# Performance work log

Hardware: AMD Instinct MI355X
Metric: run time of the kernel (lower is better)

Reference implementation:

```python
"""Hybrid parallel-branch decoder trunk (2 layers) with three causal token mixers.

Each layer: h = RMSNorm(x); one combined input projection h @ w_in whose columns are
partitioned into
  mixer A (chunked gMLP spatial gating): u, v, z_A          (3 x 512)
  mixer B (short gated conv):            x_B, B, C, z_B     (4 x 512)
  mixer C (multi-scale causal pooling):  x_C, z_C           (2 x 512)
  merge gates (one per branch):          g_A, g_B, g_C      (3 x 1024)
Each branch output is multiplied by SiLU(z_branch), projected to D_MODEL by its own
matrix, the three projections are merged by per-channel sigmoid gates, then one
output projection and a plain residual add. One final RMSNorm.

Inputs:  x (BATCH, SEQ, D_MODEL) float32, per-layer parameters stacked on a leading
DEPTH axis, final norm gain (D_MODEL,).
Output:  (BATCH, SEQ, D_MODEL).
"""
import jax, jax.numpy as jnp
from jax import lax
import numpy as np

D_MODEL = 1024
BATCH = 2
SEQ = 8192
DEPTH = 2

CHUNK = 128
A_GROUPS = 8
A_WIDTH = 512
A_HEAD = A_WIDTH // A_GROUPS
B_WIDTH = 512
CONV_WIDTH = 3
C_WIDTH = 512
POOL_WINDOWS = (2, 4, 8, 16)
C_GROUP = C_WIDTH // len(POOL_WINDOWS)
IN_TOTAL = 3 * A_WIDTH + 4 * B_WIDTH + 2 * C_WIDTH + 3 * D_MODEL
RMS_EPS = 1e-6
LN_EPS = 1e-5


def _rmsnorm(x, g):
    xf = x.astype(jnp.float32)
    y = xf * lax.rsqrt(jnp.mean(xf * xf, axis=-1, keepdims=True) + RMS_EPS)
    return (y * g.astype(jnp.float32)).astype(x.dtype)


def _layernorm(x, g, b):
    xf = x.astype(jnp.float32)
    mu = jnp.mean(xf, axis=-1, keepdims=True)
    xc = xf - mu
    var = jnp.mean(xc * xc, axis=-1, keepdims=True)
    y = xc * lax.rsqrt(var + LN_EPS)
    return (y * g.astype(jnp.float32) + b.astype(jnp.float32)).astype(x.dtype)


def _split_points():
    widths = [A_WIDTH] * 3 + [B_WIDTH] * 4 + [C_WIDTH] * 2 + [D_MODEL] * 3
    return [int(s) for s in np.cumsum(widths)[:-1]]


def _gmlp_branch(u, v, ln_g, ln_b, w_s, b_s):
    u = jax.nn.gelu(u)
    v = _layernorm(jax.nn.gelu(v), ln_g, ln_b)
    bsz, s, _ = v.shape
    vc = v.reshape(bsz, s // CHUNK, CHUNK, A_GROUPS, A_HEAD)
    causal = jnp.tril(jnp.ones((CHUNK, CHUNK), dtype=bool))
    w_m = jnp.where(causal, w_s, 0.0)
    sg = jnp.einsum('gts,bnsgc->bntgc', w_m, vc) + b_s.T[:, :, None]
    return u * sg.reshape(bsz, s, A_WIDTH)


def _shortconv_branch(xb, bg, cg, conv_w, conv_b):
    y = cg * xb
    y = lax.conv_general_dilated(
        y, conv_w[:, None, :].astype(y.dtype), window_strides=(1,),
        padding=[(CONV_WIDTH - 1, 0)], dimension_numbers=('NWC', 'WIO', 'NWC'),
        feature_group_count=B_WIDTH) + conv_b
    return bg * y


def _pool_branch(xc, w_pool, pool_scale):
    bsz, s, _ = xc.shape
    xf = xc.astype(jnp.float32).reshape(bsz, s, len(POOL_WINDOWS), C_GROUP)
    cs = jnp.cumsum(xf, axis=1)
    t_count = jnp.arange(1, s + 1, dtype=jnp.float32)
    pooled = []
    for gi, w in enumerate(POOL_WINDOWS):
        c = cs[:, :, gi]
        lag = jnp.pad(c[:, :s - w], ((0, 0), (w, 0), (0, 0)))
        cnt = jnp.minimum(t_count, float(w))[None, :, None]
        pooled.append((c - lag) / cnt)
    pooled = (jnp.stack(pooled, axis=2) - xf).astype(xc.dtype)
    y = jnp.einsum('bsgc,gcd->bsgd', pooled, w_pool).reshape(bsz, s, C_WIDTH)
    return y * pool_scale


def _hybrid_layer(x, norm_g, w_in, ln_g, ln_b, w_s, b_s, conv_w, conv_b,
                  w_pool, pool_scale, w_pa, w_pb, w_pc, w_o):
    h = _rmsnorm(x, norm_g)
    p = h @ w_in
    (u, v, z_a, x_b, b_g, c_g, z_b, x_c, z_c,
     g_a, g_b, g_c) = jnp.split(p, _split_points(), axis=-1)
    y_a = (_gmlp_branch(u, v, ln_g, ln_b, w_s, b_s) * jax.nn.silu(z_a)) @ w_pa
    y_b = (_shortconv_branch(x_b, b_g, c_g, conv_w, conv_b) * jax.nn.silu(z_b)) @ w_pb
    y_c = (_pool_branch(x_c, w_pool, pool_scale) * jax.nn.silu(z_c)) @ w_pc
    merged = (jax.nn.sigmoid(g_a) * y_a + jax.nn.sigmoid(g_b) * y_b
              + jax.nn.sigmoid(g_c) * y_c)
    return x + merged @ w_o


def setup_inputs(seed: int = 0) -> dict:
    key = jax.random.key(seed)
    ks = jax.random.split(key, 20)
    f32 = jnp.float32
    n = lambda k, shape: jax.random.normal(k, shape, dtype=f32)
    return {
        "x": n(ks[0], (BATCH, SEQ, D_MODEL)),
        "norm_g": 1.0 + 0.02 * n(ks[1], (DEPTH, D_MODEL)),
        "w_in": n(ks[2], (DEPTH, D_MODEL, IN_TOTAL)) * D_MODEL ** -0.5,
        "ln_g": 1.0 + 0.02 * n(ks[3], (DEPTH, A_WIDTH)),
        "ln_b": 0.02 * n(ks[4], (DEPTH, A_WIDTH)),
        "w_s": n(ks[5], (DEPTH, A_GROUPS, CHUNK, CHUNK)) * CHUNK ** -0.5,
        "b_s": 1.0 + 0.1 * n(ks[6], (DEPTH, A_GROUPS, CHUNK)),
        "conv_w": n(ks[7], (DEPTH, CONV_WIDTH, B_WIDTH)) * CONV_WIDTH ** -0.5,
        "conv_b": 0.02 * n(ks[8], (DEPTH, B_WIDTH)),
        "w_pool": n(ks[9], (DEPTH, len(POOL_WINDOWS), C_GROUP, C_GROUP)) * C_GROUP ** -0.5,
        "pool_scale": 1.0 + 0.02 * n(ks[10], (DEPTH, C_WIDTH)),
        "w_pa": n(ks[11], (DEPTH, A_WIDTH, D_MODEL)) * A_WIDTH ** -0.5,
        "w_pb": n(ks[12], (DEPTH, B_WIDTH, D_MODEL)) * B_WIDTH ** -0.5,
        "w_pc": n(ks[13], (DEPTH, C_WIDTH, D_MODEL)) * C_WIDTH ** -0.5,
        "w_o": n(ks[14], (DEPTH, D_MODEL, D_MODEL)) * D_MODEL ** -0.5,
        "final_g": 1.0 + 0.02 * n(ks[15], (D_MODEL,)),
    }


def reference(x, norm_g, w_in, ln_g, ln_b, w_s, b_s, conv_w, conv_b, w_pool,
              pool_scale, w_pa, w_pb, w_pc, w_o, final_g):
    for l in range(DEPTH):
        x = _hybrid_layer(x, norm_g[l], w_in[l], ln_g[l], ln_b[l], w_s[l], b_s[l],
                          conv_w[l], conv_b[l], w_pool[l], pool_scale[l],
                          w_pa[l], w_pb[l], w_pc[l], w_o[l])
    return _rmsnorm(x, final_g)
```

## Files before the change

kernel.hip:

```cpp
#include <hip/hip_runtime.h>
#include <cstdio>
#include <cstdint>


#define P1_WGM 2
#define GAS __attribute__((address_space(1)))
#define LAS __attribute__((address_space(3)))
typedef unsigned short bf16_t;
typedef short bf16x8 __attribute__((ext_vector_type(8)));
typedef float f32x4 __attribute__((ext_vector_type(4)));
typedef float f32x2 __attribute__((ext_vector_type(2)));
typedef unsigned u32x4 __attribute__((ext_vector_type(4)));
typedef unsigned u32x2 __attribute__((ext_vector_type(2)));

constexpr int SEQ = 8192, D = 1024, M = 2 * SEQ, DEPTH = 2;
constexpr int IN_TOTAL = 7680;
constexpr int NMIX = 4608;
constexpr int PITCH = NMIX + D;
constexpr int XB_COL = NMIX;
constexpr int C_U = 0, C_ZB = 512, C_ZC = 1024, C_V = 1536, C_ZA = 2048, C_XB = 2560, C_BG = 3072, C_CG = 3584, C_XC = 4096;
constexpr int C_S = 1536, C_MERGED = 1536;
constexpr int K3 = 1536;
constexpr float RMS_EPS = 1e-6f, LN_EPS = 1e-5f;

// ... 14 lines not shown
constexpr size_t GATE_GROUP_BYTES = 8 * MiB, GATE_PLANE_BYTES = 2 * MiB;
constexpr size_t WS_END = WS_WG8 + (size_t)DEPTH * 3 * D * D;
static_assert(WS_END <= 256 * MiB, "workspace map");

constexpr int NWAVES = 8;
constexpr int RING_BYTES = 131072;
constexpr int WAVE_LDS = 17920;
constexpr int LDSCTL_OFF = 143360, MISC_OFF = LDSCTL_OFF + 320;
constexpr int LDS_BYTES = 147456;

#define RLX_AGENT __ATOMIC_RELAXED, __HIP_MEMORY_SCOPE_AGENT
#define LDS_WAIT() asm volatile("s_waitcnt lgkmcnt(0)" ::: "memory")
#define VM_WAIT() asm volatile("s_waitcnt vmcnt(0)" ::: "memory")

__device__ __forceinline__ unsigned cvt_pk_bf16(float lo, float hi) { unsigned r; asm volatile("v_cvt_pk_bf16_f32 %0, %1, %2" : "=v"(r) : "v"(lo), "v"(hi)); return r; }
__device__ __forceinline__ unsigned pk4_fp8(float a, float b, float c, float d) { int w = 0; w = __builtin_amdgcn_cvt_pk_fp8_f32(a, b, w, false); w = __builtin_amdgcn_cvt_pk_fp8_f32(c, d, w, true); return (unsigned)w; }
__device__ __forceinline__ float bf_lo(unsigned w) { return __builtin_bit_cast(float, w << 16); }
__device__ __forceinline__ float bf_hi(unsigned w) { return __builtin_bit_cast(float, w & 0xffff0000u); }
__device__ __forceinline__ float sigmoid_f(float x) { return __builtin_amdgcn_rcpf(1.0f + __builtin_amdgcn_exp2f(-1.4426950409f * x)); }
__device__ __forceinline__ float silu_f(float x) { return x * sigmoid_f(x); }
__device__ __forceinline__ f32x2 bf2(unsigned w) { return (f32x2){bf_lo(w), bf_hi(w)}; }
__device__ __forceinline__ f32x2 rcp2(f32x2 d) { return (f32x2){__builtin_amdgcn_rcpf(d.x), __builtin_amdgcn_rcpf(d.y)}; }
__device__ __forceinline__ f32x2 exp2_2(f32x2 t) { return (f32x2){__builtin_amdgcn_exp2f(t.x), __builtin_amdgcn_exp2f(t.y)}; }
__device__ __forceinline__ f32x2 silu2(f32x2 x) { return x * rcp2(exp2_2(x * -1.4426950409f) + 1.0f); }
__device__ __forceinline__ f32x2 gelu2(f32x2 x) { const f32x2 t = x * x * (-2.3022081981f * 0.044715f) + (-2.3022081981f); return x * rcp2(exp2_2(x * t) + 1.0f); }
__device__ __forceinline__ float gelu_tanh_f(float x) { return x * __builtin_amdgcn_rcpf(1.0f + __builtin_amdgcn_exp2f(x * __builtin_fmaf(x * x, -2.3022081981f * 0.044715f, -2.3022081981f))); }

namespace pg8 {
constexpr int BM = 256, BK = 64, HALF = 128, HTB = HALF * BK * 2, STAGE_BYTES = 8 * HTB, NXCD = 8, WGM = 8;
__host__ __device__ __forceinline__ int lds_byte(int r, int c) { const int st = (r >> 4) * 2 + (c >> 5), rr = r & 15, cc = c & 31, ob = rr * 64 + cc * 2; return st * 1024 + (ob ^ (((ob >> 9) & 1) << 5)); }
__host__ __device__ __forceinline__ void stage_rc(int b, int& R, int& C) { const int st = b / 1024, sb = b % 1024, swz = sb ^ (((sb >> 9) & 1) << 5); R = (st >> 1) * 16 + swz / 64; C = (st & 1) * 32 + (swz % 64) / 2; }
__host__ __device__ __forceinline__ int perm32(int rho) { const int n = rho >> 4, i = rho & 15; return 8 * (i >> 2) + 4 * n + (i & 3); }

struct Unit { const char* A; const char* B; int nt; int kind; int pm, pn; };

struct TileOrder {
    int nM, nN, nwg, G, c, wgm;
    __device__ void init(int M_, int N_, int G_, int c_, int wgm_ = WGM) { nM = M_ / BM; nN = N_ / BM; nwg = nM * nN; G = G_; c = c_; wgm = wgm_; }
    __device__ bool tile(int i, int& pm, int& pn) const {
        const long L = (long)i * G + c; if (L >= nwg) return false;
        int wgid = (int)L; { const int q = nwg / NXCD, r = nwg % NXCD, xcd = wgid % NXCD, off = wgid / NXCD; wgid = (xcd < r ? xcd * (q + 1) : r * (q + 1) + (xcd - r) * q) + off; }
        const int nig = wgm * nN, gid = wgid / nig, fm = gid * wgm, gsz = (nM - fm) < wgm ? (nM - fm) : wgm;
        pm = fm + ((wgid % nig) % gsz); pn = (wgid % nig) / gsz; return true;
    }
};

typedef int i32x4 __attribute__((ext_vector_type(4)));
typedef int i32x8 __attribute__((ext_vector_type(8)));
__device__ __forceinline__ i32x8 cat16(bf16x8 lo, bf16x8 hi) { const i32x4 a = __builtin_bit_cast(i32x4, lo), b = __builtin_bit_cast(i32x4, hi); return __builtin_shufflevector(a, b, 0, 1, 2, 3, 4, 5, 6, 7); }
template <class Epi, class Sched, bool ALIGN_EPI, bool FP8 = false>
__device__ __forceinline__ void gemm_phase(LAS unsigned char* lds, const unsigned lda2, const unsigned ldb2, const Sched& S, const Epi& E) {
    int tid = threadIdx.x; asm volatile("" : "+v"(tid));
    const int wid = __builtin_amdgcn_readfirstlane(tid >> 6), lane = tid & 63, wr = wid >> 2, wc = wid & 3, fr = lane & 15, fq = lane >> 4;
    unsigned voffA[2], voffB[2];
#pragma unroll
    for (int i = 0; i < 2; ++i) { int R, C; stage_rc(tid * 16 + i * 8192, R, C); const int Rb = (R & ~31) + perm32(R & 31);
        voffA[i] = (unsigned)R * lda2 + (unsigned)C * 2u; voffB[i] = (unsigned)Rb * ldb2 + (unsigned)C * 2u; }
    const size_t kstep = (size_t)(BK * 2);
    const size_t hA = (size_t)HALF * lda2, hB = (size_t)HALF * ldb2;
    const unsigned ldsw = (unsigned)wid * 1024u;
    const int aoff = lds_byte(wr * 64 + fr, fq * 8), boff = lds_byte(wc * 32 + fr, fq * 8);
#define PG8_SA(b, h) (((b) * 2 + (h)) * HTB)
#define PG8_SB(b, h) ((4 + (b) * 2 + (h)) * HTB)
#define PG8_STAGE(bufoff, gbase, voff) do { _Pragma("unroll") for (int _i = 0; _i < 2; ++_i) \
        __builtin_amdgcn_global_load_lds((const unsigned*)((const char*)(gbase) + (voff)[_i]), (LAS unsigned*)(lds + (bufoff) + ldsw + _i * 8192), 16, 0, 0); } while (0)
#define PG8_LDA(dst, b, h) do { _Pragma("unroll") for (int m = 0; m < 4; ++m) { if constexpr (FP8) dst##8[m] = cat16(*(const LAS bf16x8*)(lds + PG8_SA(b, h) + aoff + m * 2048), *(const LAS bf16x8*)(lds + PG8_SA(b, h) + aoff + m * 2048 + 1024)); \
        else { _Pragma("unroll") for (int k = 0; k < 2; ++k) dst[m][k] = *(const LAS bf16x8*)(lds + PG8_SA(b, h) + aoff + m * 2048 + k * 1024); } } } while (0)
#define PG8_LDB(dst, b, h) do { _Pragma("unroll") for (int n = 0; n < 2; ++n) { if constexpr (FP8) dst##8[n] = cat16(*(const LAS bf16x8*)(lds + PG8_SB(b, h) + boff + n * 2048), *(const LAS bf16x8*)(lds + PG8_SB(b, h) + boff + n * 2048 + 1024)); \
        else { _Pragma("unroll") for (int k = 0; k < 2; ++k) dst[n][k] = *(const LAS bf16x8*)(lds + PG8_SB(b, h) + boff + n * 2048 + k * 1024); } } } while (0)
#define PG8_MMA(ai, bj, At, Bt) do { __builtin_amdgcn_s_setprio(1); \
        if constexpr (FP8) { _Pragma("unroll") for (int m = 0; m < 4; ++m) _Pragma("unroll") for (int n = 0; n < 2; ++n) \
            asm volatile("v_mfma_scale_f32_16x16x128_f8f6f4 %0, %1, %2, %0, %3, %3 op_sel_hi:[0,0,0]" : "+v"(acc[ai][bj][m][n]) : "v"(Bt##8[n]), "v"(At##8[m]), "v"(sc8)); \
            asm volatile("s_nop 15\n\ts_nop 7" ::: "memory"); }   \
        else { _Pragma("unroll") for (int m = 0; m < 4; ++m) _Pragma("unroll") for (int n = 0; n < 2; ++n) _Pragma("unroll") for (int k = 0; k < 2; ++k) \
            acc[ai][bj][m][n] = __builtin_amdgcn_mfma_f32_16x16x32_bf16(Bt[n][k], At[m][k], acc[ai][bj][m][n], 0, 0, 0); } \
        __builtin_amdgcn_s_setprio(0); } while (0)
#define PG8_WAIT_V(n) asm volatile("s_waitcnt vmcnt(" #n ")" ::: "memory")
#define PG8_WAIT_L(n) asm volatile("s_waitcnt lgkmcnt(" #n ")" ::: "memory")
#define PG8_BAR __builtin_amdgcn_s_barrier()
#define PG8_SCHED __builtin_amdgcn_sched_barrier(0)
    Unit cur, nxt; int ui = 0;
    if (!S.next(0, cur)) return;
    f32x4 acc[2][2][4][2];
#pragma unroll
    for (int a = 0; a < 2; ++a)
#pragma unroll
        for (int b = 0; b < 2; ++b)
#pragma unroll
            for (int m = 0; m < 4; ++m)
#pragma unroll
                for (int n = 0; n < 2; ++n) acc[a][b][m][n] = (f32x4){0.f, 0.f, 0.f, 0.f};
    bf16x8 At[4][2], B0[2][2], B1[2][2]; i32x8 At8[4], B08[2], B18[2];
    int sc8 = 0x7f7f7f7f; asm volatile("" : "+v"(sc8));
    const char* cA = cur.A; const char* cB = cur.B;
    PG8_STAGE(PG8_SB(0, 0), cB, voffB); PG8_STAGE(PG8_SB(0, 1), cB + hB, voffB); PG8_STAGE(PG8_SA(0, 0), cA, voffA); PG8_STAGE(PG8_SA(0, 1), cA + hA, voffA);
    if (wr == 1) PG8_BAR;
    PG8_WAIT_V(2); PG8_BAR;
    PG8_STAGE(PG8_SB(1, 0), cB + kstep, voffB); PG8_STAGE(PG8_SA(1, 0), cA + kstep, voffA); PG8_STAGE(PG8_SB(1, 1), cB + hB + kstep, voffB);
    PG8_WAIT_V(6); PG8_BAR;
    for (;;) {
        const bool has_next = S.next(ui + 1, nxt);
        const char* nA = has_next ? nxt.A : cA; const char* nB = has_next ? nxt.B : cB;
        const int nt = cur.nt;
#pragma unroll 1
        for (int t = 0; t < nt; t += 2) {
            const bool last = (t == nt - 2);
            const char* a1 = cA + (size_t)(t + 1) * kstep;
            const char* a2 = last ? nA : cA + (size_t)(t + 2) * kstep; const char* b2 = last ? nB : cB + (size_t)(t + 2) * kstep;
            const char* a3 = a2 + kstep; const char* b3 = b2 + kstep;
            PG8_LDB(B0, 0, 0); PG8_LDB(B1, 0, 1); PG8_SCHED; PG8_LDA(At, 0, 0); PG8_STAGE(PG8_SA(1, 1), a1 + hA, voffA);
            PG8_WAIT_V(8); PG8_WAIT_L(0); PG8_BAR; PG8_MMA(0, 0, At, B0); PG8_MMA(0, 1, At, B1); PG8_BAR; PG8_SCHED;
            PG8_LDA(At, 0, 1); PG8_STAGE(PG8_SB(0, 0), b2, voffB); PG8_STAGE(PG8_SB(0, 1), b2 + hB, voffB); PG8_STAGE(PG8_SA(0, 0), a2, voffA);
            PG8_WAIT_V(8); PG8_WAIT_L(0); PG8_BAR; PG8_MMA(1, 0, At, B0); PG8_MMA(1, 1, At, B1); PG8_BAR; PG8_SCHED;
            PG8_LDB(B0, 1, 0); PG8_LDB(B1, 1, 1); PG8_SCHED; PG8_LDA(At, 1, 0); PG8_STAGE(PG8_SA(0, 1), a2 + hA, voffA);
            PG8_WAIT_V(8); PG8_WAIT_L(0); PG8_BAR; PG8_MMA(0, 0, At, B0); PG8_MMA(0, 1, At, B1); PG8_BAR; PG8_SCHED;
            PG8_LDA(At, 1, 1); PG8_STAGE(PG8_SB(1, 0), b3, voffB); PG8_STAGE(PG8_SB(1, 1), b3 + hB, voffB); PG8_STAGE(PG8_SA(1, 0), a3, voffA);
            PG8_WAIT_V(8); PG8_WAIT_L(0); PG8_BAR; PG8_MMA(1, 0, At, B0); PG8_MMA(1, 1, At, B1); PG8_BAR; PG8_SCHED;
        }
        if constexpr (ALIGN_EPI) { if (wr == 0) PG8_BAR; }
        E(acc, cur, wr, wc, fr, fq);
        if (!has_next) break;
        cur = nxt; cA = nA; cB = nB; ++ui;
        if constexpr (ALIGN_EPI) { if (wr == 1) PG8_BAR; }
    }
    PG8_WAIT_V(0);
    if constexpr (!ALIGN_EPI) { if (wr == 0) PG8_BAR; }
    PG8_BAR;
#undef PG8_SA
#undef PG8_SB
#undef PG8_STAGE
#undef PG8_LDA
#undef PG8_LDB
#undef PG8_MMA
#undef PG8_WAIT_V
#undef PG8_WAIT_L
#undef PG8_BAR
#undef PG8_SCHED
}
}

#define XB_TMO      128
#define XB_XCNT(j)  (256  + 64 * (j))
#define XB_XSUB(j)  (1280 + 64 * (j))
#define XB_XGEN(j)  (2304 + 64 * (j))
#define XB_TOP      3328
#define XB_TOPGEN   3392
#define XCD_BAR_WORDS 3456
#define XB_SPIN_CAP (1u << 18)
__device__ __forceinline__ unsigned xb_ld(unsigned* p)              { return __hip_atomic_load(p, __ATOMIC_RELAXED, __HIP_MEMORY_SCOPE_AGENT); }
__device__ __forceinline__ unsigned xb_add(unsigned* p, unsigned v) { return __hip_atomic_fetch_add(p, v, __ATOMIC_RELAXED, __HIP_MEMORY_SCOPE_AGENT); }
__device__ __forceinline__ unsigned xb_xcc_id() { return (unsigned)__builtin_amdgcn_s_getreg((3 << 11) | 20) & 0xFu; }
#define XB_SPIN(cond, bar) do { unsigned _sp = 0; while (cond) { __builtin_amdgcn_s_sleep(1); \
// ... 121 lines not shown
        bf16_t* WoT = (bf16_t*)(ws + WS_WO) + (size_t)l * D * D;
        if (r < I_IN) {
            const int kb = r / (IN_TOTAL / 32), nb = r % (IN_TOTAL / 32), k0 = 64 * kb, n0 = 32 * nb, seg = n0 / 512;
            const float* W = a.in[2] + (size_t)l * D * IN_TOTAL; const float* gs = a.in[1] + l * D;
            if (seg < 9) { const int dseg = (seg == 0) ? 0 : (seg == 1) ? 3 : (seg == 2) ? 4 : (seg == 3) ? 5 : (seg == 4) ? 6 : (seg == 5) ? 7 : (seg == 6) ? 1 : (seg == 7) ? 8 : 2;
                p0_transpose_item(W, IN_TOTAL, k0, n0, gs, Wmix + (size_t)(dseg * 512 + (n0 & 511)) * D + k0, D, scr, lane); }
            else { const int nn = n0 - NMIX;
                p0_transpose_item_fp8(W, IN_TOTAL, k0, n0, gs, WG8_SCALE, ws + WS_WG8 + (size_t)l * 3 * D * D + (size_t)nn * D + k0, D, scr, lane); }
            continue; }
        r -= I_IN;
        if (r < 3 * I_P) { const int br = r / I_P, q = r % I_P, kb = q / (D / 32), nb = q % (D / 32), k0 = 64 * kb, n0 = 32 * nb;
            const float* W = a.in[11 + br] + (size_t)l * 512 * D;
            p0_transpose_item(W, D, k0, n0, nullptr, W3 + (size_t)n0 * K3 + br * 512 + k0, K3, scr, lane); continue; }
        r -= 3 * I_P;
        { const int kb = r / (D / 32), nb = r % (D / 32), k0 = 64 * kb, n0 = 32 * nb;
          const float* W = a.in[14] + (size_t)l * D * D;
          p0_transpose_item(W, D, k0, n0, nullptr, WoT + (size_t)n0 * D + k0, D, scr, lane); }
    }
    { bf16_t* Wm = (bf16_t*)(ws + WS_WM); const float* w_s = a.in[5];
      for (int i = gw * 64 + lane; i < DEPTH * 8 * 128 * 128 / 2; i += NGW * 64) { const int e = 2 * i, s = e & 127, t = (e >> 7) & 127;
          const f32x2 v = *(const f32x2*)(w_s + e); ((unsigned*)Wm)[i] = cvt_pk_bf16(s <= t ? v.x : 0.f, s + 1 <= t ? v.y : 0.f); } }
    { bf16_t* Wp = (bf16_t*)(ws + WS_WPOOL); const float* w_pool = a.in[9]; const float* ps = a.in[10];
      for (int i = gw * 64 + lane; i < DEPTH * 4 * 128 * 128 / 2; i += NGW * 64) { const int e = 2 * i, c = e & 127, d = (e >> 7) & 127, lg = e >> 14;
          const float sc = ps[lg * 128 + d];
          ((unsigned*)Wp)[i] = cvt_pk_bf16(w_pool[(size_t)lg * 16384 + c * 128 + d] * sc, w_pool[(size_t)lg * 16384 + (c + 1) * 128 + d] * sc); } }
}

__device__ __forceinline__ float row_rstd(const float* rss, int row, int fq) {
    const f32x4 p = *(const f32x4*)(rss + (size_t)row * 16 + fq * 4);
    float s = (p.x + p.y) + (p.z + p.w); s += __shfl_xor(s, 16); s += __shfl_xor(s, 32);
    return __builtin_amdgcn_rsqf(s * (1.0f / D) + RMS_EPS);
}
__device__ __forceinline__ float rstd_of(f32x4 p) { float s = (p.x + p.y) + (p.z + p.w); s += __shfl_xor(s, 16); s += __shfl_xor(s, 32); return __builtin_amdgcn_rsqf(s * (1.0f / D) + RMS_EPS); }
#define ZERO_ACC(acc) do { _Pragma("unroll") for (int _a = 0; _a < 2; ++_a) _Pragma("unroll") for (int _b = 0; _b < 2; ++_b) _Pragma("unroll") for (int _m = 0; _m < 4; ++_m) _Pragma("unroll") for (int _n = 0; _n < 2; ++_n) acc[_a][_b][_m][_n] = (f32x4){0.f, 0.f, 0.f, 0.f}; } while (0)

struct SchedP1 {
    pg8::TileOrder T; const char* P; const char* W;
    __device__ __forceinline__ bool next(int i, pg8::Unit& u) const { int pm, pn; if (!T.tile(i, pm, pn)) return false;
        u.pm = pm; u.pn = pn; u.kind = pn >> 1; u.nt = D / 64; u.A = P + ((size_t)pm * 256 * PITCH + XB_COL) * 2; u.B = W + (size_t)pn * 256 * D * 2; return true; }
};
struct EpiP1 {
    bf16_t* P; const float* rss; float* lns;
    __device__ __forceinline__ void operator()(f32x4 (&acc)[2][2][4][2], const pg8::Unit& u, int wr, int wc, int fr, int fq) const {
        const int seg = u.kind;
        const int act = (seg == 3) ? 1 : 0;
        unsigned lrow = (unsigned)(wr * 64 + fr); asm volatile("" : "+v"(lrow));
        const unsigned lp = (lrow * PITCH + (unsigned)(wc * 32) + 8u * (unsigned)fq) * 2u;
        const unsigned lr = lrow * 64u;
        const size_t up = (size_t)u.pm * 256 * PITCH + (size_t)u.pn * 256;
        const size_t ur = (size_t)u.pm * 256 * 16;
        f32x4 pr[2][4];
#pragma unroll
        for (int ai = 0; ai < 2; ++ai)
#pragma unroll
            for (int m = 0; m < 4; ++m) pr[ai][m] = *(const f32x4*)((const char*)(rss + ur + (ai * 128 + m * 16) * 16) + (lr + 16u * fq));
#pragma unroll
        for (int ai = 0; ai < 2; ++ai)
#pragma unroll
            for (int m = 0; m < 4; ++m) {
                const float rs = rstd_of(pr[ai][m]);
                float s1 = 0.f, s2 = 0.f;
#pragma unroll
                for (int bj = 0; bj < 2; ++bj) {
                    f32x4 v0 = acc[ai][bj][m][0] * rs, v1 = acc[ai][bj][m][1] * rs;
                    if (act == 1) {
#pragma unroll
                        for (int j = 0; j < 2; ++j) { const f32x2 g0 = gelu2((f32x2){v0[2 * j], v0[2 * j + 1]}), g1 = gelu2((f32x2){v1[2 * j], v1[2 * j + 1]});
                            v0[2 * j] = g0.x; v0[2 * j + 1] = g0.y; v1[2 * j] = g1.x; v1[2 * j + 1] = g1.y; } }
                    u32x4 w; w.x = cvt_pk_bf16(v0[0], v0[1]); w.y = cvt_pk_bf16(v0[2], v0[3]); w.z = cvt_pk_bf16(v1[0], v1[1]); w.w = cvt_pk_bf16(v1[2], v1[3]);
                    *(u32x4*)((char*)(P + up + (size_t)(ai * 128 + m * 16) * PITCH + bj * 128) + lp) = w;
                    if (seg == 3) {
#pragma unroll
                        for (int q = 0; q < 4; ++q) { const float lo = bf_lo(w[q]), hi = bf_hi(w[q]); s1 += lo + hi; s2 += lo * lo + hi * hi; } }
                }
                if (seg == 3) { s1 += __shfl_xor(s1, 16); s1 += __shfl_xor(s1, 32); s2 += __shfl_xor(s2, 16); s2 += __shfl_xor(s2, 32);
                    if (fq == 0) *(f32x2*)((char*)(lns + ur + (ai * 128 + m * 16) * 16 + ((u.pn - 6) * 4 + wc) * 2) + lr) = (f32x2){s1, s2}; }
            }
        ZERO_ACC(acc);
    }
};

struct SchedG {
    int x, r, n, c0, sq; const char* A8; const char* W8;
    __device__ __forceinline__ bool next(int i, pg8::Unit& u) const { if (i >= n) return false;
        int combo, pl;
        if (i < sq) { pl = 4 * i + (r & 3); combo = c0 + (r >> 2); } else { pl = r & 7; combo = c0 + (sq ? 4 : 0) + 2 * (i - sq) + (r >> 3); }
        const int gate = combo >> 2;
        u.pm = 8 * x + pl; u.pn = combo & 3; u.kind = gate; u.nt = D / 128;
        u.A = A8 + (size_t)u.pm * 256 * D; u.B = W8 + ((size_t)gate * D + (size_t)u.pn * 256) * D; return true; }
};
struct EpiP3G {
    unsigned char* S8; size_t gstride; unsigned rowb; const float* rss;
    __device__ __forceinline__ void operator()(f32x4 (&acc)[2][2][4][2], const pg8::Unit& u, int wr, int wc, int fr, int fq) const {
        unsigned lrow = (unsigned)(wr * 64 + fr); asm volatile("" : "+v"(lrow));
        const unsigned ls = lrow * rowb + (unsigned)(wc * 32) + 8u * (unsigned)fq;
        const unsigned lr = lrow * 64u;
        unsigned char* sb = S8 + (size_t)(u.pm >> 3) * GATE_GROUP_BYTES + (size_t)u.kind * gstride + (size_t)(u.pm & 7) * 256 * rowb + (size_t)u.pn * 256;
        const size_t ur = (size_t)u.pm * 256 * 16;
        f32x4 pr[2][4];
#pragma unroll
        for (int ai = 0; ai < 2; ++ai)
#pragma unroll
            for (int m = 0; m < 4; ++m) pr[ai][m] = *(const f32x4*)((const char*)(rss + ur + (ai * 128 + m * 16) * 16) + (lr + 16u * fq));
#pragma unroll
        for (int ai = 0; ai < 2; ++ai)
#pragma unroll
            for (int m = 0; m < 4; ++m) {
                const float rs = rstd_of(pr[ai][m]) * (-1.4426950409f / WG8_SCALE);
#pragma unroll
                for (int bj = 0; bj < 2; ++bj) { const f32x4 v0 = acc[ai][bj][m][0] * rs, v1 = acc[ai][bj][m][1] * rs;
                    unsigned w0 = 0u, w1 = 0u;
#pragma unroll
                    for (int j = 0; j < 4; ++j) { w0 = __builtin_amdgcn_cvt_pk_u8_f32(__builtin_amdgcn_rcpf(__builtin_fmaf(__builtin_amdgcn_exp2f(v0[j]), 1.0f / 255.0f, 1.0f / 255.0f)), j, w0);
                                                  w1 = __builtin_amdgcn_cvt_pk_u8_f32(__builtin_amdgcn_rcpf(__builtin_fmaf(__builtin_amdgcn_exp2f(v1[j]), 1.0f / 255.0f, 1.0f / 255.0f)), j, w1); }
                    w0 |= (((w0 - 0x01010101u) & ~w0) >> 7) & 0x01010101u; w1 |= (((w1 - 0x01010101u) & ~w1) >> 7) & 0x01010101u;
                    *(u32x2*)(sb + (size_t)(ai * 128 + m * 16) * rowb + bj * 128 + ls) = (u32x2){w0, w1}; }
            }
        ZERO_ACC(acc);
    }
};
struct SchedP3Y {
    int pm, pn; const char* P; const char* W;
    __device__ __forceinline__ bool next(int i, pg8::Unit& u) const { if (i >= 3) return false;
        u.pm = pm; u.pn = pn; u.kind = i; u.nt = 512 / 64;
        u.A = P + ((size_t)pm * 256 * PITCH + (size_t)i * 512) * 2; u.B = W + ((size_t)pn * 256 * K3 + (size_t)i * 512) * 2; return true; }
};
struct EpiP3Y {
    bf16_t* P; const unsigned char* S8; size_t gstride; unsigned rowb;
    __device__ __forceinline__ void operator()(f32x4 (&acc)[2][2][4][2], const pg8::Unit& u, int wr, int wc, int fr, int fq) const {
        const int j = u.kind; const bool fin = (j == 2);
        unsigned lrow = (unsigned)(wr * 64 + fr); asm volatile("" : "+v"(lrow));
        const unsigned ls = lrow * rowb + (unsigned)(wc * 32) + 8u * (unsigned)fq;
        const unsigned lp = (lrow * PITCH + (unsigned)(wc * 32) + 8u * (unsigned)fq) * 2u;
        const unsigned char* sb = S8 + (size_t)(u.pm >> 3) * GATE_GROUP_BYTES + (size_t)(u.pm & 7) * 256 * rowb + (size_t)u.pn * 256;
        const unsigned char* pn_ = sb + (size_t)j * gstride; const unsigned char* pd_ = sb + (size_t)(fin ? 2 : j + 1) * gstride;
        bf16_t* pmg = P + (size_t)u.pm * 256 * PITCH + C_MERGED + (size_t)u.pn * 256;
#pragma unroll
        for (int ai = 0; ai < 2; ++ai)
#pragma unroll
        for (int mh = 0; mh < 2; ++mh) {
            u32x2 sn[2][2], sd[2][2];
#pragma unroll
            for (int mm = 0; mm < 2; ++mm)
#pragma unroll
                for (int bj = 0; bj < 2; ++bj) { const size_t ro = (size_t)(ai * 128 + (mh * 2 + mm) * 16) * rowb + bj * 128;
                    sn[mm][bj] = *(const u32x2*)(pn_ + ro + ls); sd[mm][bj] = *(const u32x2*)(pd_ + ro + ls); }
#pragma unroll
            for (int mm = 0; mm < 2; ++mm)
#pragma unroll
                for (int bj = 0; bj < 2; ++bj) { const int m = mh * 2 + mm;
#pragma unroll
                    for (int n = 0; n < 2; ++n) { const unsigned sdw = fin ? 0xffffffffu : sd[mm][bj][n];
#pragma unroll
                        for (int e = 0; e < 4; ++e) { const float qn = (float)((sn[mm][bj][n] >> (8 * e)) & 0xffu), qd = (float)((sdw >> (8 * e)) & 0xffu);
                            acc[ai][bj][m][n][e] *= qn * __builtin_amdgcn_rcpf(qd); } }
                    if (fin) { const f32x4 v0 = acc[ai][bj][m][0], v1 = acc[ai][bj][m][1];
                        u32x4 w; w.x = cvt_pk_bf16(v0[0], v0[1]); w.y = cvt_pk_bf16(v0[2], v0[3]); w.z = cvt_pk_bf16(v1[0], v1[1]); w.w = cvt_pk_bf16(v1[2], v1[3]);
                        *(u32x4*)((char*)(pmg + (size_t)(ai * 128 + m * 16) * PITCH + bj * 128) + lp) = w; } }
        }
    }
};

struct SchedP4 {
    pg8::TileOrder T; const char* P; const char* W;
    __device__ __forceinline__ bool next(int i, pg8::Unit& u) const { int pm, pn; if (!T.tile(i, pm, pn)) return false;
        u.pm = pm; u.pn = pn; u.kind = 0; u.nt = D / 64; u.A = P + ((size_t)pm * 256 * PITCH + C_MERGED) * 2; u.B = W + (size_t)pn * 256 * D * 2; return true; }
};
struct EpiP4 {
    bf16_t* P; float* rss_out; unsigned char* xb8;
    __device__ __forceinline__ void operator()(f32x4 (&acc)[2][2][4][2], const pg8::Unit& u, int wr, int wc, int fr, int fq) const {
        unsigned lrow = (unsigned)(wr * 64 + fr); asm volatile("" : "+v"(lrow));
        const unsigned lc = (unsigned)(wc * 32) + 8u * (unsigned)fq;
        const unsigned lp = (lrow * PITCH + lc) * 2u, lx = (lrow * D + lc) * 4u, l8 = lrow * D + lc;
        const size_t ux = (size_t)u.pm * 256 * D + (size_t)u.pn * 256;
        bf16_t* pb = P + (size_t)u.pm * 256 * PITCH + (size_t)u.pn * 256 + XB_COL;
        float* rb = rss_out + (size_t)u.pm * 256 * 16 + u.pn * 4 + wc;
#pragma unroll
        for (int ai = 0; ai < 2; ++ai)
#pragma unroll
        for (int mh = 0; mh < 2; ++mh) {
            u32x4 hv[2][2];
#pragma unroll
            for (int mm = 0; mm < 2; ++mm)
#pragma unroll
                for (int bj = 0; bj < 2; ++bj) hv[mm][bj] = *(const u32x4*)((const char*)(pb + (size_t)(ai * 128 + (mh * 2 + mm) * 16) * PITCH + bj * 128) + lp);
#pragma unroll
            for (int mm = 0; mm < 2; ++mm) {
                const int m = mh * 2 + mm; float ss = 0.f;
#pragma unroll
                for (int bj = 0; bj < 2; ++bj) { const size_t ro = (size_t)(ai * 128 + m * 16) * D + bj * 128;
                    const f32x4 v0 = (f32x4){bf_lo(hv[mm][bj].x), bf_hi(hv[mm][bj].x), bf_lo(hv[mm][bj].y), bf_hi(hv[mm][bj].y)} + acc[ai][bj][m][0], v1 = (f32x4){bf_lo(hv[mm][bj].z), bf_hi(hv[mm][bj].z), bf_lo(hv[mm][bj].w), bf_hi(hv[mm][bj].w)} + acc[ai][bj][m][1];
                    ss += (v0[0] * v0[0] + v0[1] * v0[1]) + (v0[2] * v0[2] + v0[3] * v0[3]) + (v1[0] * v1[0] + v1[1] * v1[1]) + (v1[2] * v1[2] + v1[3] * v1[3]);
                    u32x4 w; w.x = cvt_pk_bf16(v0[0], v0[1]); w.y = cvt_pk_bf16(v0[2], v0[3]); w.z = cvt_pk_bf16(v1[0], v1[1]); w.w = cvt_pk_bf16(v1[2], v1[3]);
                    *(u32x4*)((char*)(pb + (size_t)(ai * 128 + m * 16) * PITCH + bj * 128) + lp) = w;
                    *(u32x2*)((xb8 + ux + ro) + l8) = (u32x2){pk4_fp8(v0[0], v0[1], v0[2], v0[3]), pk4_fp8(v1[0], v1[1], v1[2], v1[3])};
 }
                ss += __shfl_xor(ss, 16); ss += __shfl_xor(ss, 32);
                if (fq == 0) *(float*)((char*)(rb + (ai * 128 + m * 16) * 16) + lrow * 64u) = ss;
            }
        }
        ZERO_ACC(acc);
    }
};

struct EpiP4F {

    const bf16_t* P; float* out; float* rss_out; const float* fg; unsigned* cnt; unsigned* tmo;
    __device__ __forceinline__ void operator()(f32x4 (&acc)[2][2][4][2], const pg8::Unit& u, int wr, int wc, int fr, int fq) const {
        unsigned lrow = (unsigned)(wr * 64 + fr); asm volatile("" : "+v"(lrow));
        const unsigned lc = (unsigned)(wc * 32) + 8u * (unsigned)fq;
        const unsigned lx = (lrow * D + lc) * 4u;
        const unsigned lp = (lrow * PITCH + lc) * 2u, l8 = lrow * D + lc;
        const bf16_t* pxb = P + (size_t)u.pm * 256 * PITCH + (size_t)u.pn * 256 + XB_COL;
        const size_t ux = (size_t)u.pm * 256 * D + (size_t)u.pn * 256;
        float* rb = rss_out + (size_t)u.pm * 256 * 16 + u.pn * 4 + wc;
#pragma unroll
        for (int ai = 0; ai < 2; ++ai)
#pragma unroll
        for (int mh = 0; mh < 2; ++mh) {
            f32x4 xo[2][2][2]; u32x4 hv[2][2];
#pragma unroll
            for (int mm = 0; mm < 2; ++mm)
#pragma unroll
                for (int bj = 0; bj < 2; ++bj) hv[mm][bj] = *(const u32x4*)((const char*)(pxb + (size_t)(ai * 128 + (mh * 2 + mm) * 16) * PITCH + bj * 128) + lp);
#pragma unroll
            for (int mm = 0; mm < 2; ++mm)
#pragma unroll
                for (int bj = 0; bj < 2; ++bj)
#pragma unroll
                    for (int n = 0; n < 2; ++n) xo[mm][bj][n] = (f32x4){bf_lo(hv[mm][bj][2 * n]), bf_hi(hv[mm][bj][2 * n]), bf_lo(hv[mm][bj][2 * n + 1]), bf_hi(hv[mm][bj][2 * n + 1])};
#pragma unroll
            for (int mm = 0; mm < 2; ++mm) {
                const int m = mh * 2 + mm; float ss = 0.f;
#pragma unroll
// ... 4 lines not shown
                if (fq == 0) __hip_atomic_store((float*)((char*)(rb + (ai * 128 + m * 16) * 16) + lrow * 64u), ss, __ATOMIC_RELAXED, __HIP_MEMORY_SCOPE_AGENT);
            }
        }
        asm volatile("s_waitcnt vmcnt(0)" ::: "memory");
        const int lane = (int)(threadIdx.x & 63); const int wid = wr * 4 + wc;
        unsigned* pc = cnt + 64 * u.pm;
        if (lane == 0) __hip_atomic_fetch_add(pc, 1u, __ATOMIC_RELAXED, __HIP_MEMORY_SCOPE_AGENT);
        if (wid == 0) {
            asm volatile("buffer_inv sc1" ::: "memory");
            unsigned sp = 0;
            while ((unsigned)__builtin_amdgcn_readfirstlane(__hip_atomic_load(pc, __ATOMIC_RELAXED, __HIP_MEMORY_SCOPE_AGENT)) < 32u) {
                __builtin_amdgcn_s_sleep(1);
                if ((++sp & 255u) == 0u) { if (__hip_atomic_load(tmo, __ATOMIC_RELAXED, __HIP_MEMORY_SCOPE_AGENT)) break; if (sp > (1u << 20)) { if (lane == 0) atomicAdd(tmo, 1u); break; } } }
            asm volatile("s_waitcnt vmcnt(0)" ::: "memory");
        }
        asm volatile("" ::: "memory"); __builtin_amdgcn_s_barrier(); asm volatile("" ::: "memory");
        const unsigned lr = lrow * 64u;
        const size_t ur = (size_t)u.pm * 256 * 16;
        f32x4 pr[2][4];
#pragma unroll
        for (int ai = 0; ai < 2; ++ai)
#pragma unroll
            for (int m = 0; m < 4; ++m) pr[ai][m] = *(const f32x4*)((const char*)(rss_out + ur + (ai * 128 + m * 16) * 16) + (lr + 16u * fq));
        f32x4 gv[2][2];
#pragma unroll
        for (int bj = 0; bj < 2; ++bj) { const float* gp = (const float*)((const char*)(fg + u.pn * 256 + bj * 128) + lc * 4u); gv[bj][0] = *(const f32x4*)gp; gv[bj][1] = *(const f32x4*)(gp + 4); }
#pragma unroll
        for (int ai = 0; ai < 2; ++ai)
#pragma unroll
            for (int m = 0; m < 4; ++m) { const float rs = rstd_of(pr[ai][m]);
#pragma unroll
                for (int bj = 0; bj < 2; ++bj) { float* xq = (float*)((char*)(out + ux + (size_t)(ai * 128 + m * 16) * D + bj * 128) + lx);
                    *(f32x4*)xq = acc[ai][bj][m][0] * rs * gv[bj][0]; *(f32x4*)(xq + 4) = acc[ai][bj][m][1] * rs * gv[bj][1]; } }
        ZERO_ACC(acc);
    }
};

#define LDG(T, uptr, lboff) (*(const T*)((const char*)(uptr) + (lboff)))
#define STG(T, uptr, lboff, val) (*(T*)((char*)(uptr) + (lboff)) = (val))
typedef short s16x4 __attribute__((ext_vector_type(4)));
__device__ __forceinline__ s16x4 lds_tr16(const LAS void* p) { return __builtin_amdgcn_ds_read_tr16_b64_v4i16((LAS s16x4*)p); }
template <int TH> __device__ __forceinline__ void mixer_a_body(bf16_t* P, const float* lns, const bf16_t* Wm, const float* ln_g, const float* ln_b, const float* b_s, LAS unsigned char* wl, int n, int g, int lane) {
    constexpr int SLEN = 64 * (TH + 1), NV = SLEN / 8, NKS = 2 * (TH + 1);
    const int T0 = n * 128;
    constexpr int VB = 136;
    constexpr int OB = 272;
    const int ck = lane & 7, rsub = lane >> 3;
    const int fr = lane & 15, fq = lane >> 4;
    const unsigned lv = (unsigned)(rsub * PITCH + ck * 8) * 2u;
    const unsigned lw = (unsigned)(fr * 128 + fq * 8) * 2u;
    const bf16_t* pv = P + (size_t)T0 * PITCH + C_V + g * 64;
    u32x4 raw[NV];
#pragma unroll
    for (int q = 0; q < NV; ++q) raw[q] = LDG(u32x4, pv + (size_t)(q * 8) * PITCH, lv);
    f32x4 st[TH + 1][4];
#pragma unroll
    for (int h = 0; h <= TH; ++h)
#pragma unroll
        for (int j = 0; j < 4; ++j) st[h][j] = LDG(f32x4, lns + (size_t)(T0 + 64 * h) * 16 + 4 * j, (unsigned)lane * 64u);
    float lg[8], lb[8];
    { const f32x4 g0 = LDG(f32x4, ln_g + g * 64, (unsigned)ck * 32u), g1 = LDG(f32x4, ln_g + g * 64 + 4, (unsigned)ck * 32u), b0 = LDG(f32x4, ln_b + g * 64, (unsigned)ck * 32u), b1 = LDG(f32x4, ln_b + g * 64 + 4, (unsigned)ck * 32u);
#pragma unroll
      for (int j = 0; j < 4; ++j) { lg[j] = g0[j]; lg[4 + j] = g1[j]; lb[j] = b0[j]; lb[4 + j] = b1[j]; } }
    float mean[TH + 1], rstd[TH + 1];
#pragma unroll
    for (int h = 0; h <= TH; ++h) { const f32x4 a = st[h][0], b = st[h][1], c = st[h][2], d = st[h][3];
        const float s1 = (a.x + a.z) + (b.x + b.z) + (c.x + c.z) + (d.x + d.z), s2 = (a.y + a.w) + (b.y + b.w) + (c.y + c.w) + (d.y + d.w);
// ... 93 lines not shown
    unsigned xv[NR];
#pragma unroll
    for (int r = 0; r < NR; ++r) { const int dt = r - (W - 1); xv[r] = (dt >= 0 || tseq > 0) ? LDG(unsigned, pxc + (ptrdiff_t)dt * PITCH, (unsigned)lane * 4u) : 0u; }
    float s0 = 0.f, s1 = 0.f;
#pragma unroll
    for (int r = 0; r < NR; ++r) {
        const int dt = r - (W - 1);
        s0 += bf_lo(xv[r]); s1 += bf_hi(xv[r]);
        if (r >= W) { s0 -= bf_lo(xv[r - W]); s1 -= bf_hi(xv[r - W]); }
        if (dt >= 0) { const int pos = tseq + dt; const float inv = 1.0f / (float)((pos + 1 < W) ? (pos + 1) : W);
            *(LAS unsigned*)(pl + dt * PL_LD + 2 * lane) = cvt_pk_bf16(s0 * inv - bf_lo(xv[r]), s1 * inv - bf_hi(xv[r])); }
    }
}
__device__ __forceinline__ void mixer_c_item(bf16_t* P, const bf16_t* WpT, LAS unsigned char* wl, int item, int lane) {
    const int gi = item & 3, t0 = (item >> 2) * 32;
    constexpr int PL_LD = 136;
    constexpr int OB = 528;
    LAS bf16_t* pl = (LAS bf16_t*)wl;
    const bf16_t* pxc = P + (size_t)t0 * PITCH + C_XC + gi * 128; const int tseq = t0 % SEQ;
    if (gi == 0) mixer_c_pool<2>(pxc, pl, PL_LD, tseq, lane);
    else if (gi == 1) mixer_c_pool<4>(pxc, pl, PL_LD, tseq, lane);
    else if (gi == 2) mixer_c_pool<8>(pxc, pl, PL_LD, tseq, lane);
    else mixer_c_pool<16>(pxc, pl, PL_LD, tseq, lane);
    LDS_WAIT(); asm volatile("" ::: "memory");
    const int fr = lane & 15, fq = lane >> 4;
    const unsigned lw = (unsigned)(fr * 128 + fq * 8) * 2u;
    bf16x8 bfr[2][4];
#pragma unroll
    for (int tt = 0; tt < 2; ++tt)
#pragma unroll
        for (int ks = 0; ks < 4; ++ks) bfr[tt][ks] = *(const LAS bf16x8*)(pl + (tt * 16 + fr) * PL_LD + ks * 32 + fq * 8);
    LDS_WAIT(); asm volatile("" ::: "memory");
    const bf16_t* wg = WpT + (size_t)gi * 128 * 128;
#pragma unroll 2
    for (int dp = 0; dp < 4; ++dp) {
        bf16x8 af[2][4];
#pragma unroll
        for (int d2 = 0; d2 < 2; ++d2)
#pragma unroll
            for (int ks = 0; ks < 4; ++ks) af[d2][ks] = LDG(bf16x8, wg + (size_t)((dp * 2 + d2) * 16) * 128 + ks * 32, lw);
#pragma unroll
        for (int d2 = 0; d2 < 2; ++d2) {
            f32x4 a0 = (f32x4){0.f, 0.f, 0.f, 0.f}, a1 = a0;
#pragma unroll
            for (int ks = 0; ks < 4; ++ks) { a0 = __builtin_amdgcn_mfma_f32_16x16x32_bf16(af[d2][ks], bfr[0][ks], a0, 0, 0, 0); a1 = __builtin_amdgcn_mfma_f32_16x16x32_bf16(af[d2][ks], bfr[1][ks], a1, 0, 0, 0); }
            *(LAS f32x4*)(wl + fr * OB + ((dp * 2 + d2) * 16 + 4 * fq) * 4) = a0; *(LAS f32x4*)(wl + (16 + fr) * OB + ((dp * 2 + d2) * 16 + 4 * fq) * 4) = a1; }
    }
    LDS_WAIT(); asm volatile("" ::: "memory");
    bf16_t* pz = P + (size_t)t0 * PITCH + C_ZC + gi * 128;
    const int r4 = lane >> 4, c16 = lane & 15;
    const unsigned lz = (unsigned)(r4 * PITCH + c16 * 8) * 2u;
    u32x4 zv[8];
#pragma unroll
    for (int q = 0; q < 8; ++q) zv[q] = LDG(u32x4, pz + (size_t)(q * 4) * PITCH, lz);
#pragma unroll
    for (int q = 0; q < 8; ++q) { const int t = q * 4 + r4;
        const f32x4 s0 = *(const LAS f32x4*)(wl + t * OB + c16 * 32), s1 = *(const LAS f32x4*)(wl + t * OB + c16 * 32 + 16);
        u32x4 w;
#pragma unroll
        for (int j = 0; j < 4; ++j) { const float sa = (j < 2 ? s0[2 * j] : s1[2 * j - 4]), sb = (j < 2 ? s0[2 * j + 1] : s1[2 * j - 3]);
            { const f32x2 o = (f32x2){sa, sb} * silu2(bf2(zv[q][j])); w[j] = cvt_pk_bf16(o.x, o.y); } }
        STG(u32x4, pz + (size_t)(q * 4) * PITCH, lz, w); }
    LDS_WAIT(); asm volatile("" ::: "memory");
}

__global__ void __launch_bounds__(NWAVES * 64, 2) hybrid_fwd(Args args) {
    extern __shared__ __attribute__((aligned(16))) unsigned char lds_raw[];
    LAS unsigned char* lds = (LAS unsigned char*)lds_raw;
    volatile LAS unsigned* MISC = (volatile LAS unsigned*)(lds + MISC_OFF);
    const int tid = threadIdx.x, lane = tid & 63, wave = __builtin_amdgcn_readfirstlane(tid >> 6);
    const int G = gridDim.x; const int bx = blockIdx.x;
    const int vcu = (G % 8 == 0) ? (bx % 8) * (G / 8) + bx / 8 : bx;
    const int gw = vcu * NWAVES + wave, NGW = G * NWAVES;
// ... 110 lines not shown
```

Baseline: 727.8 us.

## Retile gate scratch layout, zero accumulators via MFMA, prefetch pool weights

Several independent changes land together. The 8-bit gate scratch moves from a row-major layout to a per-wave, fragment-contiguous tile layout so that writes and reads are dense 8-byte accesses, and the merge epilogue now loads all gate words at once. Accumulators are zeroed with MFMA instructions instead of VALU moves, and two redundant ZERO_ACC calls are removed. The FP8 per-MMA nops move to once before the epilogue, and the mixer-C pool weight loads are software-prefetched one iteration ahead. Risks include MFMA hazard correctness after dropping the per-step nops, and accumulator state where the ZERO_ACC calls were removed.

```diff
diff --git a/kernel.hip b/kernel.hip
--- a/kernel.hip
+++ b/kernel.hip
@@ -70,6 +70,7 @@
 __host__ __device__ __forceinline__ void stage_rc(int b, int& R, int& C) { const int st = b / 1024, sb = b % 1024, swz = sb ^ (((sb >> 9) & 1) << 5); R = (st >> 1) * 16 + swz / 64; C = (st & 1) * 32 + (swz % 64) / 2; }
 __host__ __device__ __forceinline__ int perm32(int rho) { const int n = rho >> 4, i = rho & 15; return 8 * (i >> 2) + 4 * n + (i & 3); }
 
+#define PG8_ZERO(acc) do { bf16x8 z_ = (bf16x8){0, 0, 0, 0, 0, 0, 0, 0}; _Pragma("unroll") for (int _a = 0; _a < 2; ++_a) _Pragma("unroll") for (int _b = 0; _b < 2; ++_b) _Pragma("unroll") for (int _m = 0; _m < 4; ++_m) _Pragma("unroll") for (int _n = 0; _n < 2; ++_n) { asm volatile("" : "+v"(z_)); acc[_a][_b][_m][_n] = __builtin_amdgcn_mfma_f32_16x16x32_bf16(z_, z_, (f32x4){0.f, 0.f, 0.f, 0.f}, 0, 0, 0); } } while (0)
 struct Unit { const char* A; const char* B; int nt; int kind; int pm, pn; };
 
 struct TileOrder {
@@ -109,7 +110,7 @@
 #define PG8_MMA(ai, bj, At, Bt) do { __builtin_amdgcn_s_setprio(1); \
         if constexpr (FP8) { _Pragma("unroll") for (int m = 0; m < 4; ++m) _Pragma("unroll") for (int n = 0; n < 2; ++n) \
             asm volatile("v_mfma_scale_f32_16x16x128_f8f6f4 %0, %1, %2, %0, %3, %3 op_sel_hi:[0,0,0]" : "+v"(acc[ai][bj][m][n]) : "v"(Bt##8[n]), "v"(At##8[m]), "v"(sc8)); \
-            asm volatile("s_nop 15\n\ts_nop 7" ::: "memory"); }   \
+            }   \
         else { _Pragma("unroll") for (int m = 0; m < 4; ++m) _Pragma("unroll") for (int n = 0; n < 2; ++n) _Pragma("unroll") for (int k = 0; k < 2; ++k) \
             acc[ai][bj][m][n] = __builtin_amdgcn_mfma_f32_16x16x32_bf16(Bt[n][k], At[m][k], acc[ai][bj][m][n], 0, 0, 0); } \
         __builtin_amdgcn_s_setprio(0); } while (0)
@@ -120,14 +121,7 @@
     Unit cur, nxt; int ui = 0;
     if (!S.next(0, cur)) return;
     f32x4 acc[2][2][4][2];
-#pragma unroll
-    for (int a = 0; a < 2; ++a)
-#pragma unroll
-        for (int b = 0; b < 2; ++b)
-#pragma unroll
-            for (int m = 0; m < 4; ++m)
-#pragma unroll
-                for (int n = 0; n < 2; ++n) acc[a][b][m][n] = (f32x4){0.f, 0.f, 0.f, 0.f};
+    PG8_ZERO(acc);
     bf16x8 At[4][2], B0[2][2], B1[2][2]; i32x8 At8[4], B08[2], B18[2];
     int sc8 = 0x7f7f7f7f; asm volatile("" : "+v"(sc8));
     const char* cA = cur.A; const char* cB = cur.B;
@@ -156,6 +150,7 @@
             PG8_WAIT_V(8); PG8_WAIT_L(0); PG8_BAR; PG8_MMA(1, 0, At, B0); PG8_MMA(1, 1, At, B1); PG8_BAR; PG8_SCHED;
         }
         if constexpr (ALIGN_EPI) { if (wr == 0) PG8_BAR; }
+        if constexpr (FP8) asm volatile("s_nop 15\n\ts_nop 7" ::: "memory");
         E(acc, cur, wr, wc, fr, fq);
         if (!has_next) break;
         cur = nxt; cA = nA; cB = nB; ++ui;
@@ -343,7 +338,7 @@
     return __builtin_amdgcn_rsqf(s * (1.0f / D) + RMS_EPS);
 }
 __device__ __forceinline__ float rstd_of(f32x4 p) { float s = (p.x + p.y) + (p.z + p.w); s += __shfl_xor(s, 16); s += __shfl_xor(s, 32); return __builtin_amdgcn_rsqf(s * (1.0f / D) + RMS_EPS); }
-#define ZERO_ACC(acc) do { _Pragma("unroll") for (int _a = 0; _a < 2; ++_a) _Pragma("unroll") for (int _b = 0; _b < 2; ++_b) _Pragma("unroll") for (int _m = 0; _m < 4; ++_m) _Pragma("unroll") for (int _n = 0; _n < 2; ++_n) acc[_a][_b][_m][_n] = (f32x4){0.f, 0.f, 0.f, 0.f}; } while (0)
+#define ZERO_ACC(acc) do { bf16x8 z_ = (bf16x8){0, 0, 0, 0, 0, 0, 0, 0}; asm volatile("" : "+v"(z_)); _Pragma("unroll") for (int _a = 0; _a < 2; ++_a) _Pragma("unroll") for (int _b = 0; _b < 2; ++_b) _Pragma("unroll") for (int _m = 0; _m < 4; ++_m) _Pragma("unroll") for (int _n = 0; _n < 2; ++_n) { asm volatile("" : "+v"(z_)); acc[_a][_b][_m][_n] = __builtin_amdgcn_mfma_f32_16x16x32_bf16(z_, z_, (f32x4){0.f, 0.f, 0.f, 0.f}, 0, 0, 0); } } while (0)
 
 struct SchedP1 {
     pg8::TileOrder T; const char* P; const char* W;
@@ -406,7 +401,8 @@
         unsigned lrow = (unsigned)(wr * 64 + fr); asm volatile("" : "+v"(lrow));
         const unsigned ls = lrow * rowb + (unsigned)(wc * 32) + 8u * (unsigned)fq;
         const unsigned lr = lrow * 64u;
-        unsigned char* sb = S8 + (size_t)(u.pm >> 3) * GATE_GROUP_BYTES + (size_t)u.kind * gstride + (size_t)(u.pm & 7) * 256 * rowb + (size_t)u.pn * 256;
+        unsigned char* sb = S8 + (size_t)(u.pm >> 3) * GATE_GROUP_BYTES + (size_t)u.kind * gstride + (size_t)((u.pm & 7) * 4 + u.pn) * 65536 + (size_t)((wr * 4 + wc) * 8192);
+        const unsigned lt = ((unsigned)fq * 16u + (unsigned)fr) * 8u;
         const size_t ur = (size_t)u.pm * 256 * 16;
         f32x4 pr[2][4];
 #pragma unroll
@@ -425,7 +421,7 @@
                     for (int j = 0; j < 4; ++j) { w0 = __builtin_amdgcn_cvt_pk_u8_f32(__builtin_amdgcn_rcpf(__builtin_fmaf(__builtin_amdgcn_exp2f(v0[j]), 1.0f / 255.0f, 1.0f / 255.0f)), j, w0);
                                                   w1 = __builtin_amdgcn_cvt_pk_u8_f32(__builtin_amdgcn_rcpf(__builtin_fmaf(__builtin_amdgcn_exp2f(v1[j]), 1.0f / 255.0f, 1.0f / 255.0f)), j, w1); }
                     w0 |= (((w0 - 0x01010101u) & ~w0) >> 7) & 0x01010101u; w1 |= (((w1 - 0x01010101u) & ~w1) >> 7) & 0x01010101u;
-                    *(u32x2*)(sb + (size_t)(ai * 128 + m * 16) * rowb + bj * 128 + ls) = (u32x2){w0, w1}; }
+                    *(u32x2*)(sb + (size_t)(((ai * 4 + m) * 2 + bj) * 512) + lt) = (u32x2){w0, w1}; }
             }
         ZERO_ACC(acc);
     }
@@ -443,32 +439,38 @@
         unsigned lrow = (unsigned)(wr * 64 + fr); asm volatile("" : "+v"(lrow));
         const unsigned ls = lrow * rowb + (unsigned)(wc * 32) + 8u * (unsigned)fq;
         const unsigned lp = (lrow * PITCH + (unsigned)(wc * 32) + 8u * (unsigned)fq) * 2u;
-        const unsigned char* sb = S8 + (size_t)(u.pm >> 3) * GATE_GROUP_BYTES + (size_t)(u.pm & 7) * 256 * rowb + (size_t)u.pn * 256;
+        const unsigned char* sb = S8 + (size_t)(u.pm >> 3) * GATE_GROUP_BYTES + (size_t)((u.pm & 7) * 4 + u.pn) * 65536 + (size_t)((wr * 4 + wc) * 8192);
+        const unsigned lt = ((unsigned)fq * 16u + (unsigned)fr) * 8u;
         const unsigned char* pn_ = sb + (size_t)j * gstride; const unsigned char* pd_ = sb + (size_t)(fin ? 2 : j + 1) * gstride;
         bf16_t* pmg = P + (size_t)u.pm * 256 * PITCH + C_MERGED + (size_t)u.pn * 256;
-#pragma unroll
-        for (int ai = 0; ai < 2; ++ai)
-#pragma unroll
-        for (int mh = 0; mh < 2; ++mh) {
-            u32x2 sn[2][2], sd[2][2];
-#pragma unroll
-            for (int mm = 0; mm < 2; ++mm)
-#pragma unroll
-                for (int bj = 0; bj < 2; ++bj) { const size_t ro = (size_t)(ai * 128 + (mh * 2 + mm) * 16) * rowb + bj * 128;
-                    sn[mm][bj] = *(const u32x2*)(pn_ + ro + ls); sd[mm][bj] = *(const u32x2*)(pd_ + ro + ls); }
-#pragma unroll
-            for (int mm = 0; mm < 2; ++mm)
-#pragma unroll
-                for (int bj = 0; bj < 2; ++bj) { const int m = mh * 2 + mm;
-#pragma unroll
-                    for (int n = 0; n < 2; ++n) { const unsigned sdw = fin ? 0xffffffffu : sd[mm][bj][n];
-#pragma unroll
-                        for (int e = 0; e < 4; ++e) { const float qn = (float)((sn[mm][bj][n] >> (8 * e)) & 0xffu), qd = (float)((sdw >> (8 * e)) & 0xffu);
+        u32x2 sn[2][4][2], sd[2][4][2];
+#pragma unroll
+        for (int ai = 0; ai < 2; ++ai)
+#pragma unroll
+            for (int m = 0; m < 4; ++m)
+#pragma unroll
+                for (int bj = 0; bj < 2; ++bj) { const size_t ro = (size_t)(((ai * 4 + m) * 2 + bj) * 512);
+                    sn[ai][m][bj] = *(const u32x2*)(pn_ + ro + lt); sd[ai][m][bj] = fin ? (u32x2){0xffffffffu, 0xffffffffu} : *(const u32x2*)(pd_ + ro + lt); }
+#pragma unroll
+        for (int ai = 0; ai < 2; ++ai)
+#pragma unroll
+            for (int m = 0; m < 4; ++m)
+#pragma unroll
+                for (int bj = 0; bj < 2; ++bj) asm volatile("" : "+v"(sn[ai][m][bj]), "+v"(sd[ai][m][bj]));
+#pragma unroll
+        for (int ai = 0; ai < 2; ++ai)
+#pragma unroll
+            for (int m = 0; m < 4; ++m)
+#pragma unroll
+                for (int bj = 0; bj < 2; ++bj) {
+#pragma unroll
+                    for (int n = 0; n < 2; ++n) { const unsigned sdw = fin ? 0xffffffffu : sd[ai][m][bj][n];
+#pragma unroll
+                        for (int e = 0; e < 4; ++e) { const float qn = (float)((sn[ai][m][bj][n] >> (8 * e)) & 0xffu), qd = (float)((sdw >> (8 * e)) & 0xffu);
                             acc[ai][bj][m][n][e] *= qn * __builtin_amdgcn_rcpf(qd); } }
                     if (fin) { const f32x4 v0 = acc[ai][bj][m][0], v1 = acc[ai][bj][m][1];
                         u32x4 w; w.x = cvt_pk_bf16(v0[0], v0[1]); w.y = cvt_pk_bf16(v0[2], v0[3]); w.z = cvt_pk_bf16(v1[0], v1[1]); w.w = cvt_pk_bf16(v1[2], v1[3]);
                         *(u32x4*)((char*)(pmg + (size_t)(ai * 128 + m * 16) * PITCH + bj * 128) + lp) = w; } }
-        }
     }
 };
 
@@ -510,7 +512,6 @@
                 if (fq == 0) *(float*)((char*)(rb + (ai * 128 + m * 16) * 16) + lrow * 64u) = ss;
             }
         }
-        ZERO_ACC(acc);
     }
 };
 
@@ -581,7 +582,6 @@
 #pragma unroll
                 for (int bj = 0; bj < 2; ++bj) { float* xq = (float*)((char*)(out + ux + (size_t)(ai * 128 + m * 16) * D + bj * 128) + lx);
                     *(f32x4*)xq = acc[ai][bj][m][0] * rs * gv[bj][0]; *(f32x4*)(xq + 4) = acc[ai][bj][m][1] * rs * gv[bj][1]; } }
-        ZERO_ACC(acc);
     }
 };
 
@@ -741,13 +741,23 @@
         for (int ks = 0; ks < 4; ++ks) bfr[tt][ks] = *(const LAS bf16x8*)(pl + (tt * 16 + fr) * PL_LD + ks * 32 + fq * 8);
     LDS_WAIT(); asm volatile("" ::: "memory");
     const bf16_t* wg = WpT + (size_t)gi * 128 * 128;
-#pragma unroll 2
+    bf16x8 afn[2][4];
+#pragma unroll
+    for (int d2 = 0; d2 < 2; ++d2)
+#pragma unroll
+        for (int ks = 0; ks < 4; ++ks) afn[d2][ks] = LDG(bf16x8, wg + (size_t)(d2 * 16) * 128 + ks * 32, lw);
+#pragma unroll 1
     for (int dp = 0; dp < 4; ++dp) {
         bf16x8 af[2][4];
 #pragma unroll
         for (int d2 = 0; d2 < 2; ++d2)
 #pragma unroll
-            for (int ks = 0; ks < 4; ++ks) af[d2][ks] = LDG(bf16x8, wg + (size_t)((dp * 2 + d2) * 16) * 128 + ks * 32, lw);
+            for (int ks = 0; ks < 4; ++ks) af[d2][ks] = afn[d2][ks];
+        if (dp < 3) {
+#pragma unroll
+            for (int d2 = 0; d2 < 2; ++d2)
+#pragma unroll
+                for (int ks = 0; ks < 4; ++ks) afn[d2][ks] = LDG(bf16x8, wg + (size_t)(((dp + 1) * 2 + d2) * 16) * 128 + ks * 32, lw); }
 #pragma unroll
         for (int d2 = 0; d2 < 2; ++d2) {
             f32x4 a0 = (f32x4){0.f, 0.f, 0.f, 0.f}, a1 = a0;
```

Measured after the change: 701.4 us. -3.6%, faster.
